# Performance work log

Hardware: AMD Instinct MI355X
Metric: run time of the kernel (lower is better)

Reference implementation:

```python
import math
import jax, jax.numpy as jnp
from jax import lax

D_MODEL = 1024
BATCH = 4
SEQ = 8192
DEPTH = 4

GRID_W = 64
CTX_LEN = 256
N_EVEN = (DEPTH + 1) // 2
N_ODD = DEPTH // 2

D_CONV = 256
CONV_WIDTH = 3
RWKV_HEADS = 12
RWKV_HD = 64
D_RWKV = RWKV_HEADS * RWKV_HD
LORA_DECAY = 64
LORA_A = 64
LORA_G = 128
RWKV_COLS = 3 * D_RWKV + 2 * LORA_DECAY + 2 * LORA_A + LORA_G
D_IN_EVEN = 3 * D_CONV + RWKV_COLS
DECAY_SCALE = math.exp(-0.5)
GN_EPS = 64e-5
DIFF_HEADS = 6
DIFF_HD = 64
DIFF_VD = 2 * DIFF_HD
D_DIFF = DIFF_HEADS * DIFF_VD
AXIS_DIM = DIFF_HD // 2
ROPE_BASE = 10000.0
Q_BLOCK = 128
GMLP_GROUPS = 4
D_GMLP = 256
GMLP_GD = D_GMLP // GMLP_GROUPS
GMLP_CHUNK = 128
D_IN_ODD = 3 * D_DIFF + 2 * D_GMLP
N_EXPERTS = 16
EC_FACTOR = 2
D_EXPERT = 2048
ALPHA = (2.0 * DEPTH) ** 0.25
BETA = (8.0 * DEPTH) ** -0.25
LN_EPS = 1e-5
RMS_EPS = 1e-5


def layer_norm(x, g, b, eps=LN_EPS):
    xf = x.astype(jnp.float32)
    mu = jnp.mean(xf, axis=-1, keepdims=True)
    var = jnp.mean(jnp.square(xf - mu), axis=-1, keepdims=True)
    return ((xf - mu) * lax.rsqrt(var + eps)).astype(x.dtype) * g + b


def rms_norm(x, g):
    xf = x.astype(jnp.float32)
    return (xf * lax.rsqrt(jnp.mean(jnp.square(xf), axis=-1, keepdims=True) + RMS_EPS)).astype(x.dtype) * g


def shift_prev(u):
    return jnp.pad(u, ((0, 0), (1, 0), (0, 0)))[:, :-1]


def shift_next(u):
    return jnp.pad(u, ((0, 0), (0, 1), (0, 0)))[:, 1:]


def short_conv_mixer(p, conv_w):
    bg, cg, xin = jnp.split(p, 3, axis=-1)
    u = cg * xin
    return bg * (conv_w[0] * shift_prev(u) + conv_w[1] * u + conv_w[2] * shift_next(u))


def rwkv_features(p, shift_mu, decay_up, decay_0, a_up, a_0, g_up, k_xi, k_alpha):
    B, T, _ = p.shape
    H, K = RWKV_HEADS, RWKV_HD
    p = p + shift_mu * (0.5 * (shift_prev(p) + shift_next(p)) - p)
    r, k, v, dd, da, dg = jnp.split(
        p, [D_RWKV, 2 * D_RWKV, 3 * D_RWKV, 3 * D_RWKV + 2 * LORA_DECAY,
            3 * D_RWKV + 2 * LORA_DECAY + 2 * LORA_A], axis=-1)
    dd = dd.reshape(B, T, 2, LORA_DECAY)
    da = da.reshape(B, T, 2, LORA_A)
    w = jnp.exp(-DECAY_SCALE * jax.nn.sigmoid(decay_0 + jnp.einsum("btdr,drc->btdc", jnp.tanh(dd), decay_up)))
    a = jax.nn.sigmoid(a_0 + jnp.einsum("btdr,drc->btdc", da, a_up))
    g = jax.nn.sigmoid(dg) @ g_up
    kk = (k * k_xi).reshape(B, T, H, K)
    kk = kk * lax.rsqrt(jnp.sum(jnp.square(kk.astype(jnp.float32)), axis=-1, keepdims=True) + 1e-12).astype(kk.dtype)
    w = w.reshape(B, T, 2, H, K)
    a = a.reshape(B, T, 2, H, K)
    k_rep = k.reshape(B, T, 1, H, K) * (1.0 + (a - 1.0) * k_alpha.reshape(H, K))
    return (r.reshape(B, T, H, K), w, kk, a, k_rep, v.reshape(B, T, H, K), g)


def wkv_scan(s0, feats, d, reverse):
    r, w, kk, a, k_rep, v, _ = feats

    def step(s, inp):
        r_t, w_t, kk_t, a_t, k_t, v_t = inp
        sa = jnp.einsum("bhvk,bhk->bhv", s, kk_t)
        s = (s * w_t[:, :, None, :] - sa[..., None] * (kk_t * a_t)[:, :, None, :]
             + v_t[..., None] * k_t[:, :, None, :])
        return s, jnp.einsum("bhvk,bhk->bhv", s, r_t)

    xs = tuple(jnp.swapaxes(z, 0, 1).astype(jnp.float32)
               for z in (r, w[:, :, d], kk, a[:, :, d], k_rep[:, :, d], v))
    s_final, ys = lax.scan(step, s0, xs, reverse=reverse)
    return s_final, jnp.swapaxes(ys, 0, 1)


def rwkv_output(y, feats, r_bonus, gn_g, gn_b):
    r, _, _, _, k_rep, v, g = feats
    B, T = r.shape[:2]
    H, K = RWKV_HEADS, RWKV_HD
    yn = layer_norm(y.astype(r.dtype), gn_g.reshape(H, K), gn_b.reshape(H, K), eps=GN_EPS)
    bonus = jnp.sum(r * jnp.mean(k_rep, axis=2) * r_bonus.reshape(H, K), axis=-1, keepdims=True) * v
    return g * (yn + bonus).reshape(B, T, D_RWKV)


def rwkv_mixer(pc, px, shift_mu, decay_up, decay_0, a_up, a_0, g_up, k_xi, k_alpha,
               r_bonus, gn_g, gn_b, ctx_out):
    fc = rwkv_features(pc, shift_mu, decay_up, decay_0, a_up, a_0, g_up, k_xi, k_alpha)
    fx = rwkv_features(px, shift_mu, decay_up, decay_0, a_up, a_0, g_up, k_xi, k_alpha)
    B = px.shape[0]
    y_c, y_x = [], []
    for d, rev in ((0, False), (1, True)):
        s0 = jnp.zeros((B, RWKV_HEADS, RWKV_HD, RWKV_HD), jnp.float32)
        s_ctx, yc_d = wkv_scan(s0, fc, d, rev)
        _, yx_d = wkv_scan(s_ctx, fx, d, rev)
        y_c.append(yc_d)
        y_x.append(yx_d)
    out_x = rwkv_output(y_x[0] + y_x[1], fx, r_bonus, gn_g, gn_b)
    out_c = rwkv_output(y_c[0] + y_c[1], fc, r_bonus, gn_g, gn_b) if ctx_out else None
    return out_c, out_x


def even_mixer(hc, hx, w_in, w_out, conv_w, shift_mu, decay_up, decay_0, a_up, a_0, g_up,
               k_xi, k_alpha, r_bonus, gn_g, gn_b, ctx_out):
    px = hx @ w_in
    pc = hc @ (w_in if ctx_out else w_in[:, 3 * D_CONV:])
    rw_c_in = pc[..., 3 * D_CONV:] if ctx_out else pc
    rw_c, rw_x = rwkv_mixer(rw_c_in, px[..., 3 * D_CONV:], shift_mu, decay_up, decay_0, a_up, a_0,
                            g_up, k_xi, k_alpha, r_bonus, gn_g, gn_b, ctx_out)
    yx = jnp.concatenate([short_conv_mixer(px[..., :3 * D_CONV], conv_w), rw_x], axis=-1) @ w_out
    yc = None
    if ctx_out:
        yc = jnp.concatenate([short_conv_mixer(pc[..., :3 * D_CONV], conv_w), rw_c], axis=-1) @ w_out
    return yc, yx


def axial_rope_tables(T):
    rows = T // GRID_W
    row = jnp.repeat(jnp.arange(rows), GRID_W).astype(jnp.float32)
    col = jnp.tile(jnp.arange(GRID_W), rows).astype(jnp.float32)
    inv = ROPE_BASE ** (-jnp.arange(0, AXIS_DIM, 2, dtype=jnp.float32) / AXIS_DIM)
    ang_r = row[:, None] * inv
    ang_c = col[:, None] * inv
    return jnp.cos(ang_r), jnp.sin(ang_r), jnp.cos(ang_c), jnp.sin(ang_c)


def rotate(x, cos, sin):
    x1, x2 = jnp.split(x, 2, axis=-1)
    cos = cos[None, :, None, None, :].astype(x.dtype)
    sin = sin[None, :, None, None, :].astype(x.dtype)
    return jnp.concatenate([x1 * cos - x2 * sin, x1 * sin + x2 * cos], axis=-1)


def axial_rope(x, tables):
    cr, sr, cc, sc = tables
    return jnp.concatenate([rotate(x[..., :AXIS_DIM], cr, sr), rotate(x[..., AXIS_DIM:], cc, sc)], axis=-1)


def diff_attn(q, k, v, lam):
    s = jnp.einsum("bhmqd,bhmkd->bhmqk", q, k).astype(jnp.float32) * (DIFF_HD ** -0.5)
    p = jax.nn.softmax(s, axis=-1)
    pd = (p[:, :, 0] - lam * p[:, :, 1]).astype(v.dtype)
    return jnp.einsum("bhqk,bhkv->bhqv", pd, v)


def diff_attention_mixer(qc, kc, vc, qx, kx, vx, lam_q1, lam_k1, lam_q2, lam_k2, subln_g, lam_init):
    B, T, _ = qx.shape
    tables = axial_rope_tables(T)

    def split_qk(z):
        return z.reshape(B, z.shape[1], DIFF_HEADS, 2, DIFF_HD)

    def to_bhm(z):
        return jnp.transpose(z, (0, 2, 3, 1, 4))

    def v_heads(z):
        return jnp.transpose(z.reshape(B, z.shape[1], DIFF_HEADS, DIFF_VD), (0, 2, 1, 3))

    def head_norm(o):
        return (rms_norm(o, subln_g) * (1.0 - lam_init)).reshape(B, o.shape[1], D_DIFF)

    lam = (jnp.exp(jnp.sum(lam_q1 * lam_k1).astype(jnp.float32))
           - jnp.exp(jnp.sum(lam_q2 * lam_k2).astype(jnp.float32)) + lam_init)
    kc_h, vc_h = to_bhm(split_qk(kc)), v_heads(vc)
    qx_h = to_bhm(axial_rope(split_qk(qx), tables))
    k_all = jnp.concatenate([kc_h, to_bhm(axial_rope(split_qk(kx), tables))], axis=3)
    v_all = jnp.concatenate([vc_h, v_heads(vx)], axis=2)
    nb = T // Q_BLOCK
    q_blocks = jnp.moveaxis(qx_h.reshape(B, DIFF_HEADS, 2, nb, Q_BLOCK, DIFF_HD), 3, 0)
    o_blocks = lax.map(lambda qb: diff_attn(qb, k_all, v_all, lam), q_blocks)
    out_x = head_norm(jnp.transpose(o_blocks, (1, 0, 3, 2, 4)).reshape(B, T, DIFF_HEADS, DIFF_VD))
    out_c = None
    if qc is not None:
        o_c = diff_attn(to_bhm(split_qk(qc)), kc_h, vc_h, lam)
        out_c = head_norm(jnp.transpose(o_c, (0, 2, 1, 3)))
    return out_c, out_x


def chunk_gmlp(p, ln_g, ln_b, ws, bs):
    B, T, _ = p.shape
    u, v = jnp.split(jax.nn.gelu(p, approximate=False), 2, axis=-1)
    v = layer_norm(v, ln_g, ln_b).reshape(B, T // GMLP_CHUNK, GMLP_CHUNK, GMLP_GROUPS, GMLP_GD)
    mixed = jnp.einsum("gpq,bnqgc->bnpgc", ws, v) + jnp.transpose(bs)[None, None, :, :, None]
    return u * mixed.reshape(B, T, D_GMLP)


def odd_mixer(hc, hx, w_in, w_out, lam_q1, lam_k1, lam_q2, lam_k2, subln_g,
              gmlp_ln_g, gmlp_ln_b, gmlp_ws, gmlp_bs, lam_init, ctx_out):
    px = hx @ w_in
    qx, kx, vx, gx = jnp.split(px, [D_DIFF, 2 * D_DIFF, 3 * D_DIFF], axis=-1)
    if ctx_out:
        qc, kc, vc, gc = jnp.split(hc @ w_in, [D_DIFF, 2 * D_DIFF, 3 * D_DIFF], axis=-1)
    else:
        kc, vc = jnp.split(hc @ w_in[:, D_DIFF:3 * D_DIFF], 2, axis=-1)
        qc, gc = None, None
    att_c, att_x = diff_attention_mixer(qc, kc, vc, qx, kx, vx, lam_q1, lam_k1, lam_q2, lam_k2,
                                        subln_g, lam_init)
    yx = jnp.concatenate([att_x, chunk_gmlp(gx, gmlp_ln_g, gmlp_ln_b, gmlp_ws, gmlp_bs)], axis=-1) @ w_out
    yc = None
    if ctx_out:
        yc = jnp.concatenate([att_c, chunk_gmlp(gc, gmlp_ln_g, gmlp_ln_b, gmlp_ws, gmlp_bs)], axis=-1) @ w_out
    return yc, yx


def expert_choice_ffn(h, w_router, w_e1, w_e3, w_e2):
    B, T, _ = h.shape
    cap = EC_FACTOR * T // N_EXPERTS
    aff = jax.nn.softmax(jnp.einsum("btd,de->bte", h, w_router).astype(jnp.float32), axis=-1)
    gate, idx = lax.top_k(jnp.swapaxes(aff, 1, 2), cap)
# ... rest of the reference not shown
```

## Files before the change

kernel.hip:

```cpp
#include <hip/hip_runtime.h>
#include <cstdio>
#include <cstdint>
#include <cmath>

#ifndef MK_MULTI
#define MK_MULTI 0
#endif
#ifndef CHUNKED_SCAN
#define CHUNKED_SCAN 1
#endif

#define GAS __attribute__((address_space(1)))
#define LAS __attribute__((address_space(3)))
typedef unsigned short bf16_t;
typedef short bf16x8 __attribute__((ext_vector_type(8)));
typedef float f32x4 __attribute__((ext_vector_type(4)));
typedef float f32x2 __attribute__((ext_vector_type(2)));
typedef float f32x16 __attribute__((ext_vector_type(16)));
typedef unsigned u32x4 __attribute__((ext_vector_type(4)));
typedef unsigned u32x2 __attribute__((ext_vector_type(2)));
typedef __bf16 bf16x2_t __attribute__((ext_vector_type(2)));

constexpr int NB = 4, TT = 8192, DM = 1024, NLAT = NB * TT, CTXL = 256, NCTX = NB * CTXL, MROWS = NLAT + NCTX;
constexpr int DEPTH = 4;
// ... 134 lines not shown
            asm volatile("s_waitcnt vmcnt(0)" ::: "memory");
        }
    }
    __syncthreads();
}

namespace pg8 {
constexpr int BM = 256, BK = 64, HALF = 128, HTB = HALF * BK * 2, STAGE_BYTES = 8 * HTB, NXCD = 8, WGM = 8;
__host__ __device__ __forceinline__ int lds_byte(int r, int c) { const int st = (r >> 4) * 2 + (c >> 5), rr = r & 15, cc = c & 31, ob = rr * 64 + cc * 2; return st * 1024 + (ob ^ (((ob >> 9) & 1) << 5)); }
__host__ __device__ __forceinline__ void stage_rc(int b, int& R, int& C) { const int st = b / 1024, sb = b % 1024, swz = sb ^ (((sb >> 9) & 1) << 5); R = (st >> 1) * 16 + swz / 64; C = (st & 1) * 32 + (swz % 64) / 2; }

struct Unit { int pm, pn, hf; };
struct Gemm { const bf16_t* A; const bf16_t* Bt; int K; };

template <int MODE> struct Order {
    int nM, nN, nwg, G, c; const int* idx; long bstride;
    __device__ __forceinline__ void init(int nM_, int nN_, int G_, int c_, const int* idx_, long bstride_) { nM = nM_; nN = nN_; nwg = nM * nN; G = G_; c = c_; idx = idx_; bstride = bstride_; }
    __device__ __forceinline__ bool next(int i, Unit& u) const {
        const long L = (long)i * G + c; if (L >= nwg) return false;
        int wgid = (int)L; { const int q = nwg / NXCD, r = nwg % NXCD, xcd = wgid % NXCD, off = wgid / NXCD; wgid = (xcd < r ? xcd * (q + 1) : r * (q + 1) + (xcd - r) * q) + off; }
        const int nig = WGM * nN, gid = wgid / nig, fm = gid * WGM, gsz = (nM - fm) < WGM ? (nM - fm) : WGM;
        u.pm = fm + ((wgid % nig) % gsz); u.pn = (wgid % nig) / gsz; u.hf = (MODE != 0 && (u.pm % 17) == 16) ? 1 : 0; return true;
    }
    __device__ __forceinline__ unsigned arow(const Unit& u, int r) const { if (MODE == 1) return (unsigned)idx[u.pm * BM + r]; return (unsigned)(u.pm * BM + r); }
    __device__ __forceinline__ long bbase(const Unit& u, int K) const { long o = (long)u.pn * BM * K; if (MODE != 0) o += (long)(u.pm / 17) * bstride; return o; }
};

template <int MODE> struct OrderExp {
    int nN, G, c0; const int* idx; long bstride;
    __device__ __forceinline__ void init(int nN_, int G_, int c_, const int* idx_, long bstride_) { nN = nN_; G = G_; c0 = c_; idx = idx_; bstride = bstride_; }
    __device__ __forceinline__ bool next(int i0, Unit& u) const {
        const int v = i0 * G + c0, i = v >> 8, c = v & 255;
        const int x = c & 7, slot = c >> 3, per = 32 / nN, nfull = 256 / (8 * per);
        if (i > nfull) return false;
        if (i < nfull) { u.pn = slot / per; const int f = (i * 8 + x) * per + (slot % per); u.pm = (f >> 4) * 17 + (f & 15); u.hf = 0; return true; }
        if (i == nfull && slot < 2 * nN) { u.pn = slot >> 1; u.pm = (x * 2 + (slot & 1)) * 17 + 16; u.hf = 1; return true; }
        return false;
    }
    __device__ __forceinline__ unsigned arow(const Unit& u, int r) const { if (MODE == 1) return (unsigned)idx[u.pm * BM + r]; return (unsigned)(u.pm * BM + r); }
    __device__ __forceinline__ long bbase(const Unit& u, int K) const { return (long)u.pn * BM * K + (long)(u.pm / 17) * bstride; }
};

template <class Epi, class Sched>
// ... 24 lines not shown
#define PG8_ROWOFFS(dst, u, tq) do { _Pragma("unroll") for (int _i = 0; _i < 2; ++_i) { int _R, _C; stage_rc((tq) * 16 + _i * 8192, _R, _C); _Pragma("unroll") for (int _h = 0; _h < 2; ++_h) dst[_h][_i] = (S.arow(u, _h * HALF + _R) * (unsigned)K + (unsigned)_C) * 2u; } } while (0)
    Unit cur, nxt; int ui = 0;
    if (!S.next(0, cur)) return;
    float zf = 0.f; asm volatile("" : "+v"(zf));
    f32x4 acc[2][2][4][2];
#pragma unroll
    for (int a = 0; a < 2; ++a)
#pragma unroll
        for (int b = 0; b < 2; ++b)
#pragma unroll
            for (int m = 0; m < 4; ++m)
#pragma unroll
                for (int n = 0; n < 2; ++n) acc[a][b][m][n] = (f32x4){zf, zf, zf, zf};
    bf16x8 At[4][2], B0[2][2], B1[2][2];
    unsigned vcur[2][2];
    PG8_ROWOFFS(vcur, cur, tid);
    const char* const Ab = (const char*)g.A;
    const char* cB = (const char*)g.Bt + (size_t)S.bbase(cur, K) * 2;
    PG8_STAGE(PG8_SB(0, 0), cB, voffB); PG8_STAGE(PG8_SB(0, 1), cB + hstep, voffB); PG8_STAGE(PG8_SA(0, 0), Ab, vcur[0]); PG8_STAGE(PG8_SA(0, 1), Ab, vcur[1]);
    if (wr == 1) PG8_BAR;
    PG8_WAIT_V(2); PG8_BAR;
    PG8_STAGE(PG8_SB(1, 0), cB + kstep, voffB); PG8_STAGE(PG8_SA(1, 0), Ab + kstep, vcur[0]); PG8_STAGE(PG8_SB(1, 1), cB + hstep + kstep, voffB);
    PG8_WAIT_V(6); PG8_BAR;
    for (;;) {
        const bool has_next = S.next(ui + 1, nxt);
        const char* nB = has_next ? (const char*)g.Bt + (size_t)S.bbase(nxt, K) * 2 : cB;
        for (int t = 0; t < nt; t += 2) {
            const bool last = (t == nt - 2);
            const char* a1 = Ab + (size_t)(t + 1) * kstep;
            const char* a2 = last ? Ab : Ab + (size_t)(t + 2) * kstep; const char* b2 = last ? nB : cB + (size_t)(t + 2) * kstep;
            const char* a3 = a2 + kstep; const char* b3 = b2 + kstep;
            PG8_LDB(B0, 0, 0); PG8_LDB(B1, 0, 1); PG8_SCHED; PG8_LDA(At, 0, 0); PG8_STAGE(PG8_SA(1, 1), a1, vcur[1]);
            PG8_WAIT_V(8); PG8_WAIT_L(0); PG8_BAR; PG8_MMA(0, 0, At, B0); PG8_MMA(0, 1, At, B1); PG8_BAR; PG8_SCHED;
            if (last && has_next) { int tq = tid; asm volatile("" : "+v"(tq)); PG8_ROWOFFS(vcur, nxt, tq); }
            PG8_LDA(At, 0, 1); PG8_STAGE(PG8_SB(0, 0), b2, voffB); PG8_STAGE(PG8_SB(0, 1), b2 + hstep, voffB); PG8_STAGE(PG8_SA(0, 0), a2, vcur[0]);
            PG8_WAIT_V(8); PG8_WAIT_L(0); PG8_BAR; if (!cur.hf) { PG8_MMA(1, 0, At, B0); PG8_MMA(1, 1, At, B1); } PG8_BAR; PG8_SCHED;
            PG8_LDB(B0, 1, 0); PG8_LDB(B1, 1, 1); PG8_SCHED; PG8_LDA(At, 1, 0); PG8_STAGE(PG8_SA(0, 1), a2, vcur[1]);
            PG8_WAIT_V(8); PG8_WAIT_L(0); PG8_BAR; PG8_MMA(0, 0, At, B0); PG8_MMA(0, 1, At, B1); PG8_BAR; PG8_SCHED;
            PG8_LDA(At, 1, 1); PG8_STAGE(PG8_SB(1, 0), b3, voffB); PG8_STAGE(PG8_SB(1, 1), b3 + hstep, voffB); PG8_STAGE(PG8_SA(1, 0), a3, vcur[0]);
            PG8_WAIT_V(8); PG8_WAIT_L(0); PG8_BAR; if (!cur.hf) { PG8_MMA(1, 0, At, B0); PG8_MMA(1, 1, At, B1); } PG8_BAR; PG8_SCHED;
        }
        if (wr == 0) PG8_BAR;
        { int tz = tid; asm volatile("" : "+v"(tz)); const int ln = tz & 63; E(acc, cur, wr, wc, ln & 15, ln >> 4); }
        if (!has_next) break;
#pragma unroll
        for (int a = 0; a < 2; ++a)
#pragma unroll
            for (int b = 0; b < 2; ++b)
#pragma unroll
                for (int m = 0; m < 4; ++m)
#pragma unroll
                    for (int n = 0; n < 2; ++n) acc[a][b][m][n] = (f32x4){zf, zf, zf, zf};
        cur = nxt; cB = nB; ++ui;
        if (wr == 1) PG8_BAR;
    }
    PG8_WAIT_V(0);
    PG8_BAR;
#undef PG8_SA
#undef PG8_SB
#undef PG8_STAGE
#undef PG8_LDA
#undef PG8_LDB
#undef PG8_MMA
#undef PG8_WAIT_V
#undef PG8_WAIT_L
#undef PG8_BAR
#undef PG8_SCHED
#undef PG8_ROWOFFS
}

#define EPI_LOOP for (int ai = 0; ai < 2; ++ai) for (int m = 0; m < 4; ++m) for (int bj = 0; bj < 2; ++bj) for (int n = 0; n < 2; ++n)
struct EpiBf16 {
    bf16_t* O; int ldc;
    __device__ __forceinline__ void operator()(const f32x4 (&acc)[2][2][4][2], const Unit& u, int wr, int wc, int fr, int fq) const {
        const int row0 = u.pm * BM + wr * 64 + fr, col0 = u.pn * BM + wc * 32 + 4 * fq;
#pragma unroll
        for (int ai = 0; ai < 2; ++ai)
#pragma unroll
            for (int m = 0; m < 4; ++m) { bf16_t* rowp = O + (size_t)(row0 + ai * HALF + m * 16) * ldc + col0;
#pragma unroll
                for (int bj = 0; bj < 2; ++bj)
#pragma unroll
                    for (int n = 0; n < 2; ++n) { const f32x4 v = acc[ai][bj][m][n]; u32x2 o; o.x = pk2(v[0], v[1]); o.y = pk2(v[2], v[3]); *(u32x2*)(rowp + bj * HALF + n * 16) = o; } }
// ... 89 lines not shown
        const int row0 = u.pm * BM + wr * 64 + fr;
        const int seg = u.pn / 3, cb = (u.pn % 3) * BM + wc * 32 + 4 * fq;
#pragma unroll
        for (int bj = 0; bj < 2; ++bj)
#pragma unroll
            for (int n = 0; n < 2; ++n) {
                const int col = cb + bj * HALF + n * 16, head = col >> 6, kx = col & 63;
                if (seg < 2) {
                    const f32x4 d0 = *(const f32x4*)(decay0 + seg * 768 + col);
#pragma unroll
                    for (int ai = 0; ai < 2; ++ai)
#pragma unroll
                        for (int m = 0; m < 4; ++m) { const int row = row0 + ai * HALF + m * 16; f32x4 w;
#pragma unroll
                            for (int j = 0; j < 4; ++j) { const float lw = -DECAY_SCALE * sigmoidf_(d0[j] + acc[ai][bj][m][n][j]); w[j] = CHUNKED_SCAN ? lw : __expf(lw); }
                            *(f32x4*)(SCN + (size_t)(row * 12 + head) * SC_REC + SC_W + seg * 256 + kx * 4) = w; }
                } else if (seg < 4) {
                    const int d = seg - 2;
                    const f32x4 a00 = *(const f32x4*)(a0 + d * 768 + col), kal = *(const f32x4*)(kalpha + col);
#pragma unroll
                    for (int ai = 0; ai < 2; ++ai)
#pragma unroll
                        for (int m = 0; m < 4; ++m) { const int row = row0 + ai * HALF + m * 16; unsigned char* base = SCN + (size_t)(row * 12 + head) * SC_REC + kx * 2;
                            const f32x4 kk = ld4bf_(base + SC_KK); const f32x4 ks = ld4bf_(base + SC_KR + 256 * d); f32x4 bb, kr;
#pragma unroll
                            for (int j = 0; j < 4; ++j) { const float a = sigmoidf_(a00[j] + acc[ai][bj][m][n][j]); bb[j] = kk[j] * a; kr[j] = ks[j] * (1.f + (a - 1.f) * kal[j]); }
                            st4bf_(base + SC_B + 256 * d, bb); st4bf_(base + SC_KR + 256 * d, kr); }
                } else {
#pragma unroll
                    for (int ai = 0; ai < 2; ++ai)
#pragma unroll
                        for (int m = 0; m < 4; ++m) { const int row = row0 + ai * HALF + m * 16; const f32x4 v = acc[ai][bj][m][n]; u32x2 o; o.x = pk2(v[0], v[1]); o.y = pk2(v[2], v[3]);
                            *(u32x2*)(G + (size_t)row * 768 + col) = o; }
                }
            }
    }
};
}

struct Args { const float* in[37]; float* out; unsigned char* ws; int lo, hi; };
enum { I_X = 0, I_C, I_CTX, I_CCTX, I_WMOD, I_BMOD, I_LNG, I_LNB, I_EWIN, I_EWOUT, I_CONVW, I_MU, I_DUP, I_D0, I_AUP, I_A0, I_GUP, I_KXI, I_KAL, I_RBON, I_GNG, I_GNB,
       I_OWIN, I_OWOUT, I_LQ1, I_LK1, I_LQ2, I_LK2, I_SUBG, I_GLNG, I_GLNB, I_GWS, I_GBS, I_WR, I_WE1, I_WE3, I_WE2 };
// ... 553 lines not shown
        for (int i = 0; i < 8; ++i) { const int piece = C.tid + NTHR * i, r = piece >> 5, part = piece & 31;
            *(u32x4*)(A2 + (size_t)(row0 + r) * DM + 768 + part * 8) = *(const LAS u32x4*)(uL + r * 264 + part * 8); }
        __syncthreads();
    }
}

__device__ __forceinline__ void phase_attn(const Ctx& C, const Args& A, int l) {
    const int i2 = l >> 1; unsigned char* ws = A.ws;
    const bf16_t* Q = (const bf16_t*)(ws + WS_Q); const bf16_t* KA = (const bf16_t*)(ws + WS_KA); const bf16_t* VT = (const bf16_t*)(ws + WS_VT); bf16_t* A2 = (bf16_t*)(ws + WS_A2);
    const float lam_init = 0.8f - 0.6f * expf(-0.3f * (float)l);
    float s1 = 0.f, s2 = 0.f;
    for (int j = 0; j < 64; ++j) { s1 += A.in[I_LQ1][i2 * 64 + j] * A.in[I_LK1][i2 * 64 + j]; s2 += A.in[I_LQ2][i2 * 64 + j] * A.in[I_LK2][i2 * 64 + j]; }
    const float lam = expf(s1) - expf(s2) + lam_init;
    const float* subg = A.in[I_SUBG] + (size_t)i2 * 128;
    const int r32 = C.lane & 31, hi = C.lane >> 5, map = C.wave >> 2, qw = C.wave & 3;
    LAS unsigned char* Kt = C.lds; LAS unsigned char* Vt = C.lds + 2 * 17408; LAS float* xch = (LAS float*)C.lds;
    const int NU = 1536 + (l == 1 ? 48 : 0);
    for (int n = C.vcu; n < NU; n += C.G) {
        int bh, qt; bool isctx = false;
        if (n < 1536) { const int round = n >> 8, slot = n & 255; bh = (slot >> 5) * 3 + (round >> 1); qt = (round & 1) * 32 + (slot & 31); }
        else { isctx = true; bh = (n - 1536) >> 1; qt = (n - 1536) & 1; }
        const int b = bh / 6, h = bh % 6;
        const int qrow0 = isctx ? NLAT + b * CTXL + qt * 128 : b * TT + qt * 128;
        const int NT = isctx ? CTXL / 64 : LKEYS / 64;
        const bf16_t* Kb = KA + (size_t)b * LKEYS * 768 + h * 128;
        const bf16_t* Vb = VT + (size_t)(b * 6 + h) * 128 * LKEYS;
        bf16x8 qf[4];
        { const bf16_t* qp = Q + (size_t)(qrow0 + qw * 32 + r32) * 768 + h * 128 + map * 64 + 8 * hi;
#pragma unroll
          for (int ks = 0; ks < 4; ++ks) qf[ks] = *(const bf16x8*)(qp + ks * 16); }
        f32x16 O[4];
#pragma unroll
        for (int d = 0; d < 4; ++d)
#pragma unroll
            for (int i = 0; i < 16; ++i) O[d][i] = 0.f;
        float m = 0.f, lsum = 0.f;
        u32x4 kreg[2], vreg[2];
#define AT_LOAD(t) do { _Pragma("unroll") for (int i = 0; i < 2; ++i) { const int piece = C.tid + NTHR * i; \
            kreg[i] = *(const u32x4*)(Kb + (size_t)((t) * 64 + (piece >> 4)) * 768 + (piece & 15) * 8); \
            vreg[i] = *(const u32x4*)(Vb + (size_t)(piece >> 3) * LKEYS + (t) * 64 + (piece & 7) * 8); } } while (0)
#define AT_STORE(bi) do { _Pragma("unroll") for (int i = 0; i < 2; ++i) { const int piece = C.tid + NTHR * i; \
            *(LAS u32x4*)(Kt + (bi) * 17408 + (piece >> 4) * 272 + (piece & 15) * 16) = kreg[i]; \
            LAS unsigned char* vd = Vt + (bi) * 18432 + (piece >> 3) * 144 + ((piece & 7) >> 1) * 32 + (piece & 1) * 8; \
            *(LAS u32x2*)vd = (u32x2){vreg[i].x, vreg[i].y}; *(LAS u32x2*)(vd + 16) = (u32x2){vreg[i].z, vreg[i].w}; } } while (0)
        AT_LOAD(0); AT_STORE(0); __syncthreads();
        for (int t = 0; t < NT; ++t) {
            if (t + 1 < NT) AT_LOAD(t + 1);
            const int bi = t & 1;
            const LAS unsigned char* kb = Kt + bi * 17408 + r32 * 272 + map * 128 + hi * 16;
            const LAS unsigned char* vb = Vt + bi * 18432 + r32 * 144 + hi * 16;
            bf16x8 kf[8];
#pragma unroll
            for (int ks = 0; ks < 4; ++ks) { kf[2 * ks] = *(const LAS bf16x8*)(kb + ks * 32); kf[2 * ks + 1] = *(const LAS bf16x8*)(kb + 32 * 272 + ks * 32); }
            u32x4 va[4], vc[4];
#define AT_LDV(dst, d) do { _Pragma("unroll") for (int kst = 0; kst < 4; ++kst) dst[kst] = *(const LAS u32x4*)(vb + (d) * (32 * 144) + kst * 32); } while (0)
#define AT_PV(src, d) do { _Pragma("unroll") for (int kst = 0; kst < 4; ++kst) O[d] = __builtin_amdgcn_mfma_f32_32x32x16_bf16(__builtin_bit_cast(bf16x8, src[kst]), pb[kst], O[d], 0, 0, 0); } while (0)
            AT_LDV(va, 0);
            __builtin_amdgcn_sched_barrier(0);
            f32x16 p0, p1;
            { const float nm = -m;
#pragma unroll
              for (int i = 0; i < 16; ++i) { p0[i] = nm; p1[i] = nm; } }
#pragma unroll
            for (int ks = 0; ks < 4; ++ks) { p0 = __builtin_amdgcn_mfma_f32_32x32x16_bf16(kf[2 * ks], qf[ks], p0, 0, 0, 0); p1 = __builtin_amdgcn_mfma_f32_32x32x16_bf16(kf[2 * ks + 1], qf[ks], p1, 0, 0, 0); }
            asm volatile("s_nop 15\n\ts_nop 7" : "+v"(p0), "+v"(p1));
            float mx = max3f(p0[0], p0[1], p1[0]), mx2 = max3f(p0[2], p0[3], p1[1]); mx = max3f(mx, p1[2], p1[3]);
#pragma unroll
            for (int i = 4; i < 16; i += 4) { mx = max3f(mx, p0[i], p0[i + 1]); mx2 = max3f(mx2, p0[i + 2], p0[i + 3]); mx = max3f(mx, p1[i], p1[i + 1]); mx2 = max3f(mx2, p1[i + 2], p1[i + 3]); }
            mx = fmaxf(mx, mx2);
            { auto rr = __builtin_amdgcn_permlane32_swap(__float_as_uint(mx), __float_as_uint(mx), false, false); mx = fmaxf(__uint_as_float(rr[0]), __uint_as_float(rr[1])); }
            if (t == 0 || __any(mx > 8.f)) { const float dl = (t == 0) ? mx : fmaxf(mx, 0.f); const float sc = __builtin_amdgcn_exp2f(-dl); lsum *= sc;
#pragma unroll
                for (int d = 0; d < 4; ++d)
#pragma unroll
                    for (int i = 0; i < 16; ++i) O[d][i] *= sc;
#pragma unroll
                for (int i = 0; i < 16; ++i) { p0[i] -= dl; p1[i] -= dl; }
                m += dl; }
            float ps = 0.f, ps2 = 0.f;
#pragma unroll
            for (int i = 0; i < 16; ++i) { p0[i] = __builtin_amdgcn_exp2f(p0[i]); p1[i] = __builtin_amdgcn_exp2f(p1[i]); ps += p0[i]; ps2 += p1[i]; }
            lsum += ps + ps2;
            bf16x8 pb[4];
            { u32x4 w; w.x = pk2(p0[0], p0[1]); w.y = pk2(p0[2], p0[3]); w.z = pk2(p0[4], p0[5]); w.w = pk2(p0[6], p0[7]); pb[0] = __builtin_bit_cast(bf16x8, w);
              w.x = pk2(p0[8], p0[9]); w.y = pk2(p0[10], p0[11]); w.z = pk2(p0[12], p0[13]); w.w = pk2(p0[14], p0[15]); pb[1] = __builtin_bit_cast(bf16x8, w);
              w.x = pk2(p1[0], p1[1]); w.y = pk2(p1[2], p1[3]); w.z = pk2(p1[4], p1[5]); w.w = pk2(p1[6], p1[7]); pb[2] = __builtin_bit_cast(bf16x8, w);
              w.x = pk2(p1[8], p1[9]); w.y = pk2(p1[10], p1[11]); w.z = pk2(p1[12], p1[13]); w.w = pk2(p1[14], p1[15]); pb[3] = __builtin_bit_cast(bf16x8, w); }
            __builtin_amdgcn_sched_barrier(0);
            AT_LDV(vc, 1); __builtin_amdgcn_sched_barrier(0); AT_PV(va, 0); __builtin_amdgcn_sched_barrier(0);
            AT_LDV(va, 2); __builtin_amdgcn_sched_barrier(0); AT_PV(vc, 1); __builtin_amdgcn_sched_barrier(0);
            AT_LDV(vc, 3); __builtin_amdgcn_sched_barrier(0); AT_PV(va, 2); __builtin_amdgcn_sched_barrier(0);
            AT_PV(vc, 3);
            if (t + 1 < NT) AT_STORE((t + 1) & 1);
            __syncthreads();
        }
#undef AT_LDV
#undef AT_PV
#undef AT_LOAD
#undef AT_STORE
        const float ltot = lsum + __shfl_xor(lsum, 32);
        const float invl = 1.f / ltot;
        if (map == 1) { const float f = lam * invl;
#pragma unroll
            for (int d = 0; d < 4; ++d)
#pragma unroll
                for (int i = 0; i < 16; ++i) xch[(qw * 64 + d * 16 + i) * 64 + C.lane] = O[d][i] * f; }
        __syncthreads();
        if (map == 0) { float ss = 0.f;
#pragma unroll
            for (int d = 0; d < 4; ++d)
#pragma unroll
                for (int i = 0; i < 16; ++i) { const float o = O[d][i] * invl - xch[(qw * 64 + d * 16 + i) * 64 + C.lane]; O[d][i] = o; ss += o * o; }
            ss += __shfl_xor(ss, 32);
            const float rn = rsqrtf(ss * (1.f / 128.f) + RMS_EPS) * (1.f - lam_init);
// ... 139 lines not shown
            if (l < DEPTH - 1) { const float* mn = MODN + mi * 6144; st4bf(H + (size_t)row * DM + col, x2 * (*(const f32x4*)(mn + DM + col) + 1.f) + *(const f32x4*)(mn + col)); }
            else if (row < NLAT) *(f32x4*)(A.out + (size_t)row * DM + col) = x2; }
    }
}


#ifndef GEMM_NOINLINE
#define GEMM_NOINLINE 0
#endif
#if GEMM_NOINLINE
#define GEMM_FN __device__ __noinline__
#else
#define GEMM_FN __device__ __forceinline__
#endif
GEMM_FN void gphase_in(LAS unsigned char* lds, unsigned char* ws, int nN, int G) {
    pg8::Gemm g{(const bf16_t*)(ws + WS_H), (const bf16_t*)(ws + WS_WIN), DM}; pg8::Order<0> S; S.init(MROWS / 256, nN, G, (int)blockIdx.x, nullptr, 0);
    pg8::EpiBf16 E{(bf16_t*)(ws + WS_P), P_LD}; pg8::gemm_phase(lds, g, S, E); }
GEMM_FN void gphase_in_odd(LAS unsigned char* lds, unsigned char* ws, int G) {
    pg8::Gemm g{(const bf16_t*)(ws + WS_H), (const bf16_t*)(ws + WS_WIN), DM}; pg8::Order<0> S; S.init(MROWS / 256, D_IN_ODD / 256, G, (int)blockIdx.x, nullptr, 0);
    pg8::EpiOdd E{(bf16_t*)(ws + WS_P), (bf16_t*)(ws + WS_Q), (bf16_t*)(ws + WS_KA), (const float*)(ws + WS_ROPE)}; pg8::gemm_phase(lds, g, S, E); }
GEMM_FN void gphase_lora(LAS unsigned char* lds, unsigned char* ws, const float* d0, const float* a0, const float* kal, int G) {
    pg8::Gemm g{(const bf16_t*)(ws + WS_LIN), (const bf16_t*)(ws + WS_WLORA), LORA_K}; pg8::Order<0> S; S.init(MROWS / 256, LORA_N / 256, G, (int)blockIdx.x, nullptr, 0);
    pg8::EpiLora E{ws + WS_SCN, (bf16_t*)(ws + WS_G), d0, a0, kal}; pg8::gemm_phase(lds, g, S, E); }
GEMM_FN void gphase_out(LAS unsigned char* lds, unsigned char* ws, const float* modl, int G) {
    pg8::Gemm g{(const bf16_t*)(ws + WS_A2), (const bf16_t*)(ws + WS_WOUT), DM}; pg8::Order<0> S; S.init(MROWS / 256, DM / 256, G, (int)blockIdx.x, nullptr, 0);
    pg8::EpiRes E{(float*)(ws + WS_X), modl}; pg8::gemm_phase(lds, g, S, E); }
GEMM_FN void gphase_e1(LAS unsigned char* lds, unsigned char* ws, int G, int l) {
    pg8::Gemm g{(const bf16_t*)(ws + WS_H), (const bf16_t*)(ws + WS_WE13 + (size_t)(l & 1) * WE13_BYTES), DM}; pg8::EpiSwiGLU E{(bf16_t*)(ws + WS_HID)};
    pg8::OrderExp<1> S; S.init(4096 / 256, G, (int)blockIdx.x, (const int*)(ws + WS_IDX), (long)4096 * DM); pg8::gemm_phase(lds, g, S, E); }
GEMM_FN void gphase_e2(LAS unsigned char* lds, unsigned char* ws, int G, int l) {
    pg8::Gemm g{(const bf16_t*)(ws + WS_HID), (const bf16_t*)(ws + WS_WE2 + (size_t)(l & 1) * WE2_BYTES), D_EXP}; pg8::EpiYE E{(bf16_t*)(ws + WS_YE), (const float*)(ws + WS_GATE)};
    pg8::OrderExp<2> S; S.init(DM / 256, G, (int)blockIdx.x, nullptr, (long)DM * D_EXP); pg8::gemm_phase(lds, g, S, E); }

constexpr int NSLOT = 13;
constexpr int NSTEP = 1 + DEPTH * NSLOT;
__global__ void __launch_bounds__(NTHR, 2) mk_fwd(Args KA) {
    extern __shared__ __attribute__((aligned(16))) unsigned char lds_raw[];
    volatile LAS unsigned* MISC = (volatile LAS unsigned*)((LAS unsigned char*)lds_raw + LDS_MISC);
    if (threadIdx.x < 16) MISC[threadIdx.x] = 0u;
    if (threadIdx.x == 0) { LAS unsigned long long* tb = (LAS unsigned long long*)((LAS unsigned char*)lds_raw + LDS_PTAB);
#pragma unroll
        for (int i = 0; i < 37; ++i) tb[i] = (unsigned long long)KA.in[i];
        tb[37] = (unsigned long long)KA.out; tb[38] = (unsigned long long)KA.ws; }
    __syncthreads();
    const int lo = KA.lo, hi = KA.hi;
    unsigned bar_x = 0;
    if (hi - lo > 1) { const XcdBarrier b0 = xcd_barrier_post((unsigned*)(KA.ws + WS_CTL), MISC); bar_x = b0.x; }
// ... 100 lines not shown
```

Before: 13.45 ms.

## Use direct-to-LDS DMA with software-pipelined QK in attention, scalar A offsets in GEMM

The differential-attention inner loop stops staging K/V through registers and uses global_load_lds with XOR-swizzled LDS layouts. It also software-pipelines QK^T for the next key tile against the softmax/PV of the current one. The GEMM core computes a wave-uniform A base pointer for non-gather schedules, so it no longer needs per-lane row offsets, and it forces block index and grid size into scalar registers. Sched barriers are added in the LoRA epilogue stores. Together these aim to cut VGPR pressure, LDS store traffic and latency exposure, at the cost of more complex scheduling and rescaling of the prefetched scores.

```diff
diff --git a/kernel.hip b/kernel.hip
--- a/kernel.hip
+++ b/kernel.hip
@@ -172,6 +172,7 @@
 struct Gemm { const bf16_t* A; const bf16_t* Bt; int K; };
 
 template <int MODE> struct Order {
+    static constexpr bool GATHER = (MODE == 1);
     int nM, nN, nwg, G, c; const int* idx; long bstride;
     __device__ __forceinline__ void init(int nM_, int nN_, int G_, int c_, const int* idx_, long bstride_) { nM = nM_; nN = nN_; nwg = nM * nN; G = G_; c = c_; idx = idx_; bstride = bstride_; }
     __device__ __forceinline__ bool next(int i, Unit& u) const {
@@ -185,6 +186,7 @@
 };
 
 template <int MODE> struct OrderExp {
+    static constexpr bool GATHER = (MODE == 1);
     int nN, G, c0; const int* idx; long bstride;
     __device__ __forceinline__ void init(int nN_, int G_, int c_, const int* idx_, long bstride_) { nN = nN_; G = G_; c0 = c_; idx = idx_; bstride = bstride_; }
     __device__ __forceinline__ bool next(int i0, Unit& u) const {
@@ -239,30 +241,34 @@
                 for (int n = 0; n < 2; ++n) acc[a][b][m][n] = (f32x4){zf, zf, zf, zf};
     bf16x8 At[4][2], B0[2][2], B1[2][2];
     unsigned vcur[2][2];
-    PG8_ROWOFFS(vcur, cur, tid);
+    if constexpr (Sched::GATHER) { PG8_ROWOFFS(vcur, cur, tid); }
     const char* const Ab = (const char*)g.A;
+    const char* cA = Sched::GATHER ? Ab : Ab + (size_t)(unsigned)__builtin_amdgcn_readfirstlane((int)S.arow(cur, 0)) * K * 2;
+#define PG8_STAGEA(bufoff, ptr, h) do { if constexpr (Sched::GATHER) { PG8_STAGE(bufoff, ptr, vcur[h]); } else { PG8_STAGE(bufoff, (ptr) + (h) * hstep, voffB); } } while (0)
     const char* cB = (const char*)g.Bt + (size_t)S.bbase(cur, K) * 2;
-    PG8_STAGE(PG8_SB(0, 0), cB, voffB); PG8_STAGE(PG8_SB(0, 1), cB + hstep, voffB); PG8_STAGE(PG8_SA(0, 0), Ab, vcur[0]); PG8_STAGE(PG8_SA(0, 1), Ab, vcur[1]);
+    PG8_STAGE(PG8_SB(0, 0), cB, voffB); PG8_STAGE(PG8_SB(0, 1), cB + hstep, voffB); PG8_STAGEA(PG8_SA(0, 0), cA, 0); PG8_STAGEA(PG8_SA(0, 1), cA, 1);
     if (wr == 1) PG8_BAR;
     PG8_WAIT_V(2); PG8_BAR;
-    PG8_STAGE(PG8_SB(1, 0), cB + kstep, voffB); PG8_STAGE(PG8_SA(1, 0), Ab + kstep, vcur[0]); PG8_STAGE(PG8_SB(1, 1), cB + hstep + kstep, voffB);
+    PG8_STAGE(PG8_SB(1, 0), cB + kstep, voffB); PG8_STAGEA(PG8_SA(1, 0), cA + kstep, 0); PG8_STAGE(PG8_SB(1, 1), cB + hstep + kstep, voffB);
     PG8_WAIT_V(6); PG8_BAR;
     for (;;) {
         const bool has_next = S.next(ui + 1, nxt);
         const char* nB = has_next ? (const char*)g.Bt + (size_t)S.bbase(nxt, K) * 2 : cB;
+        const char* nA = (Sched::GATHER || !has_next) ? cA : Ab + (size_t)(unsigned)__builtin_amdgcn_readfirstlane((int)S.arow(nxt, 0)) * K * 2;
+#pragma unroll 1
         for (int t = 0; t < nt; t += 2) {
             const bool last = (t == nt - 2);
-            const char* a1 = Ab + (size_t)(t + 1) * kstep;
-            const char* a2 = last ? Ab : Ab + (size_t)(t + 2) * kstep; const char* b2 = last ? nB : cB + (size_t)(t + 2) * kstep;
+            const char* a1 = cA + (size_t)(t + 1) * kstep;
+            const char* a2 = last ? nA : cA + (size_t)(t + 2) * kstep; const char* b2 = last ? nB : cB + (size_t)(t + 2) * kstep;
             const char* a3 = a2 + kstep; const char* b3 = b2 + kstep;
-            PG8_LDB(B0, 0, 0); PG8_LDB(B1, 0, 1); PG8_SCHED; PG8_LDA(At, 0, 0); PG8_STAGE(PG8_SA(1, 1), a1, vcur[1]);
+            PG8_LDB(B0, 0, 0); PG8_LDB(B1, 0, 1); PG8_SCHED; PG8_LDA(At, 0, 0); PG8_STAGEA(PG8_SA(1, 1), a1, 1);
             PG8_WAIT_V(8); PG8_WAIT_L(0); PG8_BAR; PG8_MMA(0, 0, At, B0); PG8_MMA(0, 1, At, B1); PG8_BAR; PG8_SCHED;
-            if (last && has_next) { int tq = tid; asm volatile("" : "+v"(tq)); PG8_ROWOFFS(vcur, nxt, tq); }
-            PG8_LDA(At, 0, 1); PG8_STAGE(PG8_SB(0, 0), b2, voffB); PG8_STAGE(PG8_SB(0, 1), b2 + hstep, voffB); PG8_STAGE(PG8_SA(0, 0), a2, vcur[0]);
+            if constexpr (Sched::GATHER) { if (last && has_next) { int tq = tid; asm volatile("" : "+v"(tq)); PG8_ROWOFFS(vcur, nxt, tq); } }
+            PG8_LDA(At, 0, 1); PG8_STAGE(PG8_SB(0, 0), b2, voffB); PG8_STAGE(PG8_SB(0, 1), b2 + hstep, voffB); PG8_STAGEA(PG8_SA(0, 0), a2, 0);
             PG8_WAIT_V(8); PG8_WAIT_L(0); PG8_BAR; if (!cur.hf) { PG8_MMA(1, 0, At, B0); PG8_MMA(1, 1, At, B1); } PG8_BAR; PG8_SCHED;
-            PG8_LDB(B0, 1, 0); PG8_LDB(B1, 1, 1); PG8_SCHED; PG8_LDA(At, 1, 0); PG8_STAGE(PG8_SA(0, 1), a2, vcur[1]);
+            PG8_LDB(B0, 1, 0); PG8_LDB(B1, 1, 1); PG8_SCHED; PG8_LDA(At, 1, 0); PG8_STAGEA(PG8_SA(0, 1), a2, 1);
             PG8_WAIT_V(8); PG8_WAIT_L(0); PG8_BAR; PG8_MMA(0, 0, At, B0); PG8_MMA(0, 1, At, B1); PG8_BAR; PG8_SCHED;
-            PG8_LDA(At, 1, 1); PG8_STAGE(PG8_SB(1, 0), b3, voffB); PG8_STAGE(PG8_SB(1, 1), b3 + hstep, voffB); PG8_STAGE(PG8_SA(1, 0), a3, vcur[0]);
+            PG8_LDA(At, 1, 1); PG8_STAGE(PG8_SB(1, 0), b3, voffB); PG8_STAGE(PG8_SB(1, 1), b3 + hstep, voffB); PG8_STAGEA(PG8_SA(1, 0), a3, 0);
             PG8_WAIT_V(8); PG8_WAIT_L(0); PG8_BAR; if (!cur.hf) { PG8_MMA(1, 0, At, B0); PG8_MMA(1, 1, At, B1); } PG8_BAR; PG8_SCHED;
         }
         if (wr == 0) PG8_BAR;
@@ -276,7 +282,7 @@
                 for (int m = 0; m < 4; ++m)
 #pragma unroll
                     for (int n = 0; n < 2; ++n) acc[a][b][m][n] = (f32x4){zf, zf, zf, zf};
-        cur = nxt; cB = nB; ++ui;
+        cur = nxt; cB = nB; cA = nA; ++ui;
         if (wr == 1) PG8_BAR;
     }
     PG8_WAIT_V(0);
@@ -292,6 +298,7 @@
 #undef PG8_BAR
 #undef PG8_SCHED
 #undef PG8_ROWOFFS
+#undef PG8_STAGEA
 }
 
 #define EPI_LOOP for (int ai = 0; ai < 2; ++ai) for (int m = 0; m < 4; ++m) for (int bj = 0; bj < 2; ++bj) for (int n = 0; n < 2; ++n)
@@ -411,7 +418,7 @@
                         for (int m = 0; m < 4; ++m) { const int row = row0 + ai * HALF + m * 16; f32x4 w;
 #pragma unroll
                             for (int j = 0; j < 4; ++j) { const float lw = -DECAY_SCALE * sigmoidf_(d0[j] + acc[ai][bj][m][n][j]); w[j] = CHUNKED_SCAN ? lw : __expf(lw); }
-                            *(f32x4*)(SCN + (size_t)(row * 12 + head) * SC_REC + SC_W + seg * 256 + kx * 4) = w; }
+                            *(f32x4*)(SCN + (size_t)(row * 12 + head) * SC_REC + SC_W + seg * 256 + kx * 4) = w; __builtin_amdgcn_sched_barrier(0); }
                 } else if (seg < 4) {
                     const int d = seg - 2;
                     const f32x4 a00 = *(const f32x4*)(a0 + d * 768 + col), kal = *(const f32x4*)(kalpha + col);
@@ -422,7 +429,7 @@
                             const f32x4 kk = ld4bf_(base + SC_KK); const f32x4 ks = ld4bf_(base + SC_KR + 256 * d); f32x4 bb, kr;
 #pragma unroll
                             for (int j = 0; j < 4; ++j) { const float a = sigmoidf_(a00[j] + acc[ai][bj][m][n][j]); bb[j] = kk[j] * a; kr[j] = ks[j] * (1.f + (a - 1.f) * kal[j]); }
-                            st4bf_(base + SC_B + 256 * d, bb); st4bf_(base + SC_KR + 256 * d, kr); }
+                            st4bf_(base + SC_B + 256 * d, bb); st4bf_(base + SC_KR + 256 * d, kr); __builtin_amdgcn_sched_barrier(0); }
                 } else {
 #pragma unroll
                     for (int ai = 0; ai < 2; ++ai)
@@ -1006,7 +1013,7 @@
     const float lam = expf(s1) - expf(s2) + lam_init;
     const float* subg = A.in[I_SUBG] + (size_t)i2 * 128;
     const int r32 = C.lane & 31, hi = C.lane >> 5, map = C.wave >> 2, qw = C.wave & 3;
-    LAS unsigned char* Kt = C.lds; LAS unsigned char* Vt = C.lds + 2 * 17408; LAS float* xch = (LAS float*)C.lds;
+    LAS unsigned char* Kt = C.lds; LAS unsigned char* Vt = C.lds + 2 * 16384; LAS float* xch = (LAS float*)C.lds;
     const int NU = 1536 + (l == 1 ? 48 : 0);
     for (int n = C.vcu; n < NU; n += C.G) {
         int bh, qt; bool isctx = false;
@@ -1027,69 +1034,68 @@
 #pragma unroll
             for (int i = 0; i < 16; ++i) O[d][i] = 0.f;
         float m = 0.f, lsum = 0.f;
-        u32x4 kreg[2], vreg[2];
-#define AT_LOAD(t) do { _Pragma("unroll") for (int i = 0; i < 2; ++i) { const int piece = C.tid + NTHR * i; \
-            kreg[i] = *(const u32x4*)(Kb + (size_t)((t) * 64 + (piece >> 4)) * 768 + (piece & 15) * 8); \
-            vreg[i] = *(const u32x4*)(Vb + (size_t)(piece >> 3) * LKEYS + (t) * 64 + (piece & 7) * 8); } } while (0)
-#define AT_STORE(bi) do { _Pragma("unroll") for (int i = 0; i < 2; ++i) { const int piece = C.tid + NTHR * i; \
-            *(LAS u32x4*)(Kt + (bi) * 17408 + (piece >> 4) * 272 + (piece & 15) * 16) = kreg[i]; \
-            LAS unsigned char* vd = Vt + (bi) * 18432 + (piece >> 3) * 144 + ((piece & 7) >> 1) * 32 + (piece & 1) * 8; \
-            *(LAS u32x2*)vd = (u32x2){vreg[i].x, vreg[i].y}; *(LAS u32x2*)(vd + 16) = (u32x2){vreg[i].z, vreg[i].w}; } } while (0)
-        AT_LOAD(0); AT_STORE(0); __syncthreads();
-        for (int t = 0; t < NT; ++t) {
-            if (t + 1 < NT) AT_LOAD(t + 1);
-            const int bi = t & 1;
-            const LAS unsigned char* kb = Kt + bi * 17408 + r32 * 272 + map * 128 + hi * 16;
-            const LAS unsigned char* vb = Vt + bi * 18432 + r32 * 144 + hi * 16;
-            bf16x8 kf[8];
-#pragma unroll
-            for (int ks = 0; ks < 4; ++ks) { kf[2 * ks] = *(const LAS bf16x8*)(kb + ks * 32); kf[2 * ks + 1] = *(const LAS bf16x8*)(kb + 32 * 272 + ks * 32); }
-            u32x4 va[4], vc[4];
-#define AT_LDV(dst, d) do { _Pragma("unroll") for (int kst = 0; kst < 4; ++kst) dst[kst] = *(const LAS u32x4*)(vb + (d) * (32 * 144) + kst * 32); } while (0)
+        unsigned ksrc[2], vsrc[2];
+#pragma unroll
+        for (int i = 0; i < 2; ++i) { const int row = 4 * (2 * C.wave + i) + (C.lane >> 4), x = row & 15, pi = x < 4 ? x : x < 8 ? x + 4 : x < 12 ? x - 4 : x;
+            ksrc[i] = (unsigned)(((row & ~15) + pi) * 768 + (((C.lane & 15) ^ x) * 8));
+            const int d = 8 * (2 * C.wave + i) + (C.lane >> 3); vsrc[i] = (unsigned)(d * LKEYS + (((C.lane & 7) ^ ((d >> 1) & 7)) * 8)); }
+#define AT_DMA_K(tt, slot) do { _Pragma("unroll") for (int i = 0; i < 2; ++i) __builtin_amdgcn_global_load_lds((const unsigned*)(Kb + (size_t)(tt) * 64 * 768 + ksrc[i]), (LAS unsigned*)(Kt + (slot) * 16384 + (2 * C.wave + i) * 1024), 16, 0, 0); } while (0)
+#define AT_DMA_V(tt, slot) do { _Pragma("unroll") for (int i = 0; i < 2; ++i) __builtin_amdgcn_global_load_lds((const unsigned*)(Vb + (size_t)(tt) * 64 + vsrc[i]), (LAS unsigned*)(Vt + (slot) * 16384 + (2 * C.wave + i) * 1024), 16, 0, 0); } while (0)
+#define AT_BAR() asm volatile("s_waitcnt vmcnt(0) lgkmcnt(0)\n\ts_barrier" ::: "memory")
+#define AT_SB() __builtin_amdgcn_sched_barrier(0)
+        const int ksw = r32 & 15, vsw = (r32 >> 1) & 7;
+#define AT_QK(P0, P1, ks_) do { const float nm_ = -m; _Pragma("unroll") for (int i = 0; i < 16; ++i) { P0[i] = nm_; P1[i] = nm_; } \
+            const LAS unsigned char* kbp_ = Kt + (ks_) * 16384 + r32 * 256; \
+            _Pragma("unroll") for (int ks = 0; ks < 4; ++ks) { const int co_ = ((map * 8 + ks * 2 + hi) ^ ksw) * 16; \
+                P0 = __builtin_amdgcn_mfma_f32_32x32x16_bf16(*(const LAS bf16x8*)(kbp_ + co_), qf[ks], P0, 0, 0, 0); P1 = __builtin_amdgcn_mfma_f32_32x32x16_bf16(*(const LAS bf16x8*)(kbp_ + 32 * 256 + co_), qf[ks], P1, 0, 0, 0); } } while (0)
+#define AT_LDV(dst, vs_, d) do { _Pragma("unroll") for (int kst = 0; kst < 4; ++kst) dst[kst] = *(const LAS u32x4*)(Vt + (vs_) * 16384 + ((d) * 32 + r32) * 128 + (((kst * 2 + hi) ^ vsw) * 16)); } while (0)
 #define AT_PV(src, d) do { _Pragma("unroll") for (int kst = 0; kst < 4; ++kst) O[d] = __builtin_amdgcn_mfma_f32_32x32x16_bf16(__builtin_bit_cast(bf16x8, src[kst]), pb[kst], O[d], 0, 0, 0); } while (0)
-            AT_LDV(va, 0);
-            __builtin_amdgcn_sched_barrier(0);
-            f32x16 p0, p1;
-            { const float nm = -m;
-#pragma unroll
-              for (int i = 0; i < 16; ++i) { p0[i] = nm; p1[i] = nm; } }
-#pragma unroll
-            for (int ks = 0; ks < 4; ++ks) { p0 = __builtin_amdgcn_mfma_f32_32x32x16_bf16(kf[2 * ks], qf[ks], p0, 0, 0, 0); p1 = __builtin_amdgcn_mfma_f32_32x32x16_bf16(kf[2 * ks + 1], qf[ks], p1, 0, 0, 0); }
-            asm volatile("s_nop 15\n\ts_nop 7" : "+v"(p0), "+v"(p1));
-            float mx = max3f(p0[0], p0[1], p1[0]), mx2 = max3f(p0[2], p0[3], p1[1]); mx = max3f(mx, p1[2], p1[3]);
-#pragma unroll
-            for (int i = 4; i < 16; i += 4) { mx = max3f(mx, p0[i], p0[i + 1]); mx2 = max3f(mx2, p0[i + 2], p0[i + 3]); mx = max3f(mx, p1[i], p1[i + 1]); mx2 = max3f(mx2, p1[i + 2], p1[i + 3]); }
-            mx = fmaxf(mx, mx2);
-            { auto rr = __builtin_amdgcn_permlane32_swap(__float_as_uint(mx), __float_as_uint(mx), false, false); mx = fmaxf(__uint_as_float(rr[0]), __uint_as_float(rr[1])); }
-            if (t == 0 || __any(mx > 8.f)) { const float dl = (t == 0) ? mx : fmaxf(mx, 0.f); const float sc = __builtin_amdgcn_exp2f(-dl); lsum *= sc;
-#pragma unroll
-                for (int d = 0; d < 4; ++d)
-#pragma unroll
-                    for (int i = 0; i < 16; ++i) O[d][i] *= sc;
-#pragma unroll
-                for (int i = 0; i < 16; ++i) { p0[i] -= dl; p1[i] -= dl; }
-                m += dl; }
-            float ps = 0.f, ps2 = 0.f;
-#pragma unroll
-            for (int i = 0; i < 16; ++i) { p0[i] = __builtin_amdgcn_exp2f(p0[i]); p1[i] = __builtin_amdgcn_exp2f(p1[i]); ps += p0[i]; ps2 += p1[i]; }
-            lsum += ps + ps2;
-            bf16x8 pb[4];
-            { u32x4 w; w.x = pk2(p0[0], p0[1]); w.y = pk2(p0[2], p0[3]); w.z = pk2(p0[4], p0[5]); w.w = pk2(p0[6], p0[7]); pb[0] = __builtin_bit_cast(bf16x8, w);
-              w.x = pk2(p0[8], p0[9]); w.y = pk2(p0[10], p0[11]); w.z = pk2(p0[12], p0[13]); w.w = pk2(p0[14], p0[15]); pb[1] = __builtin_bit_cast(bf16x8, w);
-              w.x = pk2(p1[0], p1[1]); w.y = pk2(p1[2], p1[3]); w.z = pk2(p1[4], p1[5]); w.w = pk2(p1[6], p1[7]); pb[2] = __builtin_bit_cast(bf16x8, w);
-              w.x = pk2(p1[8], p1[9]); w.y = pk2(p1[10], p1[11]); w.z = pk2(p1[12], p1[13]); w.w = pk2(p1[14], p1[15]); pb[3] = __builtin_bit_cast(bf16x8, w); }
-            __builtin_amdgcn_sched_barrier(0);
-            AT_LDV(vc, 1); __builtin_amdgcn_sched_barrier(0); AT_PV(va, 0); __builtin_amdgcn_sched_barrier(0);
-            AT_LDV(va, 2); __builtin_amdgcn_sched_barrier(0); AT_PV(vc, 1); __builtin_amdgcn_sched_barrier(0);
-            AT_LDV(vc, 3); __builtin_amdgcn_sched_barrier(0); AT_PV(va, 2); __builtin_amdgcn_sched_barrier(0);
-            AT_PV(vc, 3);
-            if (t + 1 < NT) AT_STORE((t + 1) & 1);
-            __syncthreads();
+#define AT_SOFTPV(P0, P1, N0, N1, first, hasn, vs_) do { \
+            asm volatile("s_nop 15\n\ts_nop 7" : "+v"(P0), "+v"(P1)); \
+            float mx = max3f(P0[0], P0[1], P1[0]), mx2 = max3f(P0[2], P0[3], P1[1]); mx = max3f(mx, P1[2], P1[3]); \
+            _Pragma("unroll") for (int i = 4; i < 16; i += 4) { mx = max3f(mx, P0[i], P0[i + 1]); mx2 = max3f(mx2, P0[i + 2], P0[i + 3]); mx = max3f(mx, P1[i], P1[i + 1]); mx2 = max3f(mx2, P1[i + 2], P1[i + 3]); } \
+            mx = fmaxf(mx, mx2); \
+            { auto rr = __builtin_amdgcn_permlane32_swap(__float_as_uint(mx), __float_as_uint(mx), false, false); mx = fmaxf(__uint_as_float(rr[0]), __uint_as_float(rr[1])); } \
+            if ((first) || __any(mx > 8.f)) { const float dl = (first) ? mx : fmaxf(mx, 0.f); const float sc = __builtin_amdgcn_exp2f(-dl); lsum *= sc; \
+                _Pragma("unroll") for (int d = 0; d < 4; ++d) _Pragma("unroll") for (int i = 0; i < 16; ++i) O[d][i] *= sc; \
+                _Pragma("unroll") for (int i = 0; i < 16; ++i) { P0[i] -= dl; P1[i] -= dl; } \
+                if (hasn) { asm volatile("s_nop 15\n\ts_nop 7" : "+v"(N0), "+v"(N1)); _Pragma("unroll") for (int i = 0; i < 16; ++i) { N0[i] -= dl; N1[i] -= dl; } } \
+                m += dl; } \
+            float ps = 0.f, ps2 = 0.f; \
+            _Pragma("unroll") for (int i = 0; i < 16; ++i) { P0[i] = __builtin_amdgcn_exp2f(P0[i]); P1[i] = __builtin_amdgcn_exp2f(P1[i]); ps += P0[i]; ps2 += P1[i]; } \
+            lsum += ps + ps2; \
+            bf16x8 pb[4]; \
+            { u32x4 w; w.x = pk2(P0[0], P0[1]); w.y = pk2(P0[2], P0[3]); w.z = pk2(P0[4], P0[5]); w.w = pk2(P0[6], P0[7]); pb[0] = __builtin_bit_cast(bf16x8, w); \
+              w.x = pk2(P0[8], P0[9]); w.y = pk2(P0[10], P0[11]); w.z = pk2(P0[12], P0[13]); w.w = pk2(P0[14], P0[15]); pb[1] = __builtin_bit_cast(bf16x8, w); \
+              w.x = pk2(P1[0], P1[1]); w.y = pk2(P1[2], P1[3]); w.z = pk2(P1[4], P1[5]); w.w = pk2(P1[6], P1[7]); pb[2] = __builtin_bit_cast(bf16x8, w); \
+              w.x = pk2(P1[8], P1[9]); w.y = pk2(P1[10], P1[11]); w.z = pk2(P1[12], P1[13]); w.w = pk2(P1[14], P1[15]); pb[3] = __builtin_bit_cast(bf16x8, w); } \
+            u32x4 va[4]; \
+            AT_LDV(va, vs_, 0); AT_SB(); AT_PV(va, 0); AT_SB(); AT_LDV(va, vs_, 1); AT_SB(); AT_PV(va, 1); AT_SB(); AT_LDV(va, vs_, 2); AT_SB(); AT_PV(va, 2); AT_SB(); AT_LDV(va, vs_, 3); AT_SB(); AT_PV(va, 3); AT_SB(); } while (0)
+        f32x16 pA0, pA1, pB0, pB1;
+        AT_DMA_K(0, 0); AT_DMA_V(0, 0); AT_DMA_K(1, 1);
+        AT_BAR();
+        AT_QK(pA0, pA1, 0);
+        asm volatile("s_waitcnt lgkmcnt(0)\n\ts_barrier" ::: "memory");
+        for (int t = 0; t < NT; t += 2) {
+            if (t + 2 < NT) AT_DMA_K(t + 2, 0);
+            AT_DMA_V(t + 1, 1);
+            AT_SB(); AT_QK(pB0, pB1, 1); AT_SB();
+            AT_SOFTPV(pA0, pA1, pB0, pB1, t == 0, true, 0);
+            AT_BAR();
+            if (t + 3 < NT) AT_DMA_K(t + 3, 1);
+            if (t + 2 < NT) AT_DMA_V(t + 2, 0);
+            AT_SB(); if (t + 2 < NT) { AT_QK(pA0, pA1, 0); } AT_SB();
+            AT_SOFTPV(pB0, pB1, pA0, pA1, false, t + 2 < NT, 1);
+            AT_BAR();
         }
+#undef AT_DMA_K
+#undef AT_DMA_V
+#undef AT_BAR
+#undef AT_SB
+#undef AT_QK
 #undef AT_LDV
 #undef AT_PV
-#undef AT_LOAD
-#undef AT_STORE
+#undef AT_SOFTPV
         const float ltot = lsum + __shfl_xor(lsum, 32);
         const float invl = 1.f / ltot;
         if (map == 1) { const float f = lam * invl;
@@ -1259,23 +1265,29 @@
 #define GEMM_FN __device__ __forceinline__
 #endif
 GEMM_FN void gphase_in(LAS unsigned char* lds, unsigned char* ws, int nN, int G) {
-    pg8::Gemm g{(const bf16_t*)(ws + WS_H), (const bf16_t*)(ws + WS_WIN), DM}; pg8::Order<0> S; S.init(MROWS / 256, nN, G, (int)blockIdx.x, nullptr, 0);
+    int bx = blockIdx.x; asm volatile("" : "+s"(bx), "+s"(G));
+    pg8::Gemm g{(const bf16_t*)(ws + WS_H), (const bf16_t*)(ws + WS_WIN), DM}; pg8::Order<0> S; S.init(MROWS / 256, nN, G, bx, nullptr, 0);
     pg8::EpiBf16 E{(bf16_t*)(ws + WS_P), P_LD}; pg8::gemm_phase(lds, g, S, E); }
 GEMM_FN void gphase_in_odd(LAS unsigned char* lds, unsigned char* ws, int G) {
-    pg8::Gemm g{(const bf16_t*)(ws + WS_H), (const bf16_t*)(ws + WS_WIN), DM}; pg8::Order<0> S; S.init(MROWS / 256, D_IN_ODD / 256, G, (int)blockIdx.x, nullptr, 0);
+    int bx = blockIdx.x; asm volatile("" : "+s"(bx), "+s"(G));
+    pg8::Gemm g{(const bf16_t*)(ws + WS_H), (const bf16_t*)(ws + WS_WIN), DM}; pg8::Order<0> S; S.init(MROWS / 256, D_IN_ODD / 256, G, bx, nullptr, 0);
     pg8::EpiOdd E{(bf16_t*)(ws + WS_P), (bf16_t*)(ws + WS_Q), (bf16_t*)(ws + WS_KA), (const float*)(ws + WS_ROPE)}; pg8::gemm_phase(lds, g, S, E); }
 GEMM_FN void gphase_lora(LAS unsigned char* lds, unsigned char* ws, const float* d0, const float* a0, const float* kal, int G) {
-    pg8::Gemm g{(const bf16_t*)(ws + WS_LIN), (const bf16_t*)(ws + WS_WLORA), LORA_K}; pg8::Order<0> S; S.init(MROWS / 256, LORA_N / 256, G, (int)blockIdx.x, nullptr, 0);
+    int bx = blockIdx.x; asm volatile("" : "+s"(bx), "+s"(G));
+    pg8::Gemm g{(const bf16_t*)(ws + WS_LIN), (const bf16_t*)(ws + WS_WLORA), LORA_K}; pg8::Order<0> S; S.init(MROWS / 256, LORA_N / 256, G, bx, nullptr, 0);
     pg8::EpiLora E{ws + WS_SCN, (bf16_t*)(ws + WS_G), d0, a0, kal}; pg8::gemm_phase(lds, g, S, E); }
 GEMM_FN void gphase_out(LAS unsigned char* lds, unsigned char* ws, const float* modl, int G) {
-    pg8::Gemm g{(const bf16_t*)(ws + WS_A2), (const bf16_t*)(ws + WS_WOUT), DM}; pg8::Order<0> S; S.init(MROWS / 256, DM / 256, G, (int)blockIdx.x, nullptr, 0);
+    int bx = blockIdx.x; asm volatile("" : "+s"(bx), "+s"(G));
+    pg8::Gemm g{(const bf16_t*)(ws + WS_A2), (const bf16_t*)(ws + WS_WOUT), DM}; pg8::Order<0> S; S.init(MROWS / 256, DM / 256, G, bx, nullptr, 0);
     pg8::EpiRes E{(float*)(ws + WS_X), modl}; pg8::gemm_phase(lds, g, S, E); }
 GEMM_FN void gphase_e1(LAS unsigned char* lds, unsigned char* ws, int G, int l) {
+    int bx = blockIdx.x; asm volatile("" : "+s"(bx), "+s"(G));
     pg8::Gemm g{(const bf16_t*)(ws + WS_H), (const bf16_t*)(ws + WS_WE13 + (size_t)(l & 1) * WE13_BYTES), DM}; pg8::EpiSwiGLU E{(bf16_t*)(ws + WS_HID)};
-    pg8::OrderExp<1> S; S.init(4096 / 256, G, (int)blockIdx.x, (const int*)(ws + WS_IDX), (long)4096 * DM); pg8::gemm_phase(lds, g, S, E); }
+    pg8::OrderExp<1> S; S.init(4096 / 256, G, bx, (const int*)(ws + WS_IDX), (long)4096 * DM); pg8::gemm_phase(lds, g, S, E); }
 GEMM_FN void gphase_e2(LAS unsigned char* lds, unsigned char* ws, int G, int l) {
+    int bx = blockIdx.x; asm volatile("" : "+s"(bx), "+s"(G));
     pg8::Gemm g{(const bf16_t*)(ws + WS_HID), (const bf16_t*)(ws + WS_WE2 + (size_t)(l & 1) * WE2_BYTES), D_EXP}; pg8::EpiYE E{(bf16_t*)(ws + WS_YE), (const float*)(ws + WS_GATE)};
-    pg8::OrderExp<2> S; S.init(DM / 256, G, (int)blockIdx.x, nullptr, (long)DM * D_EXP); pg8::gemm_phase(lds, g, S, E); }
+    pg8::OrderExp<2> S; S.init(DM / 256, G, bx, nullptr, (long)DM * D_EXP); pg8::gemm_phase(lds, g, S, E); }
 
 constexpr int NSLOT = 13;
 constexpr int NSTEP = 1 + DEPTH * NSLOT;
```

Measured after the change: 13.30 ms. Within noise of the previous version (-1.2%).
